# Performance work log

Measured on AMD Instinct MI355X. Metric: run time of the kernel, lower is better.

## Reference

```python
import jax, jax.numpy as jnp
from jax import lax

D_MODEL = 1024
BATCH = 8
SEQ = 4096
DEPTH = 2

GRID_W = 64
CTX_LEN = 256
N_EVEN = (DEPTH + 1) // 2
N_ODD = DEPTH // 2
RMS_EPS = 1e-6

HEAD_DIM = 64
CONV_CH = D_MODEL // 2
CONV_K = 3
ATT_Q_HEADS = (D_MODEL // 2) // HEAD_DIM
ATT_KV_HEADS = ATT_Q_HEADS // 4
ATT_GROUP = ATT_Q_HEADS // ATT_KV_HEADS
ATT_Q_DIM = ATT_Q_HEADS * HEAD_DIM
ATT_KV_DIM = ATT_KV_HEADS * HEAD_DIM
IN_SPLITS = (CONV_CH, 2 * CONV_CH, 3 * CONV_CH, 3 * CONV_CH + ATT_Q_DIM, 3 * CONV_CH + ATT_Q_DIM + ATT_KV_DIM)
IN_PROJ_DIM = 3 * CONV_CH + ATT_Q_DIM + 2 * ATT_KV_DIM
Q_BLOCK = 128
ATT_SCALE = HEAD_DIM ** -0.5
ROPE_THETA = 10000.0
ROPE_AXIS_DIM = HEAD_DIM // 2

RWKV_HEAD = 64
RWKV_HEADS = D_MODEL // RWKV_HEAD
DECAY_LORA = 64
ICLR_LORA = 64
GATE_LORA = 128
GN_EPS = 64e-5
L2_EPS = 1e-12

PEER_HEADS = 8
PEER_NKEYS = 128
PEER_EXPERTS = PEER_NKEYS * PEER_NKEYS
PEER_TOPK = 16
PEER_QDIM = 256
PEER_HALF = PEER_QDIM // 2
PEER_CHUNK = 128


def rms_norm(x, gain):
    xf = x.astype(jnp.float32)
    y = xf * lax.rsqrt(jnp.mean(xf * xf, axis=-1, keepdims=True) + RMS_EPS)
    return (y * gain.astype(jnp.float32)).astype(x.dtype)


def modulate(x, shift, scale):
    return x * (1 + scale) + shift


def rope_2d_tables(seq_len):
    t = jnp.arange(seq_len, dtype=jnp.int32)
    row = (t // GRID_W).astype(jnp.float32)
    col = (t % GRID_W).astype(jnp.float32)
    inv_freq = ROPE_THETA ** (-jnp.arange(0, ROPE_AXIS_DIM, 2, dtype=jnp.float32) / ROPE_AXIS_DIM)
    ang = jnp.concatenate([row[:, None] * inv_freq, col[:, None] * inv_freq], axis=-1)
    return jnp.cos(ang), jnp.sin(ang)


def apply_rope(x, cos, sin):
    shp = x.shape
    xf = x.astype(jnp.float32).reshape(shp[:-1] + (shp[-1] // 2, 2))
    x1, x2 = xf[..., 0], xf[..., 1]
    bshape = (cos.shape[0],) + (1,) * (x.ndim - 3) + (cos.shape[1],)
    c, s = cos.reshape(bshape), sin.reshape(bshape)
    out = jnp.stack([x1 * c - x2 * s, x1 * s + x2 * c], axis=-1)
    return out.reshape(shp).astype(x.dtype)


def short_conv(x, w):
    T = x.shape[1]
    pad = CONV_K // 2
    xp = jnp.pad(x, ((0, 0), (pad, pad), (0, 0)))
    return sum(xp[:, j:j + T] * w[j] for j in range(CONV_K))


def block_attention(q, k, v):
    B, T = q.shape[:2]
    nb = T // Q_BLOCK
    qb = jnp.moveaxis(q.reshape(B, nb, Q_BLOCK, ATT_KV_HEADS, ATT_GROUP, HEAD_DIM), 1, 0)

    def one_block(qblk):
        s = jnp.einsum('bqkgd,bskd->bkgqs', qblk, k, preferred_element_type=jnp.float32) * ATT_SCALE
        p = jax.nn.softmax(s, axis=-1).astype(v.dtype)
        return jnp.einsum('bkgqs,bskd->bqkgd', p, v)

    out = lax.map(one_block, qb)
    return jnp.moveaxis(out, 0, 1).reshape(B, T, ATT_Q_DIM)


def conv_attn_mixer(xn_c, xn_l, w_in, conv_w, q_gain, k_gain, w_out, rope_cos, rope_sin, need_ctx_out):
    B, S, _ = xn_l.shape
    L = xn_c.shape[1]
    h_l, gb_l, gc_l, q_l, k_l, v_l = jnp.split(xn_l @ w_in, IN_SPLITS, axis=-1)
    h_c, gb_c, gc_c, q_c, k_c, v_c = jnp.split(xn_c @ w_in, IN_SPLITS, axis=-1)
    k_l = apply_rope(rms_norm(k_l.reshape(B, S, ATT_KV_HEADS, HEAD_DIM), k_gain), rope_cos, rope_sin)
    k_c = rms_norm(k_c.reshape(B, L, ATT_KV_HEADS, HEAD_DIM), k_gain)
    v_l = v_l.reshape(B, S, ATT_KV_HEADS, HEAD_DIM)
    v_c = v_c.reshape(B, L, ATT_KV_HEADS, HEAD_DIM)
    q_l = apply_rope(rms_norm(q_l.reshape(B, S, ATT_Q_HEADS, HEAD_DIM), q_gain), rope_cos, rope_sin)
    att_l = block_attention(q_l.reshape(B, S, ATT_KV_HEADS, ATT_GROUP, HEAD_DIM),
                            jnp.concatenate([k_c, k_l], axis=1), jnp.concatenate([v_c, v_l], axis=1))
    conv_l = gb_l * short_conv(gc_l * h_l, conv_w)
    y_l = jnp.concatenate([conv_l, att_l], axis=-1) @ w_out
    y_c = None
    if need_ctx_out:
        q_c = rms_norm(q_c.reshape(B, L, ATT_Q_HEADS, HEAD_DIM), q_gain)
        att_c = block_attention(q_c.reshape(B, L, ATT_KV_HEADS, ATT_GROUP, HEAD_DIM), k_c, v_c)
        conv_c = gb_c * short_conv(gc_c * h_c, conv_w)
        y_c = jnp.concatenate([conv_c, att_c], axis=-1) @ w_out
    return y_l, y_c


def shift_latent(x):
    B, S, D = x.shape
    rows = S // GRID_W
    q = D // 4
    g = x.reshape(B, rows, GRID_W, D)
    left = jnp.pad(g[:, :, :-1, 0:q], ((0, 0), (0, 0), (1, 0), (0, 0)))
    right = jnp.pad(g[:, :, 1:, q:2 * q], ((0, 0), (0, 0), (0, 1), (0, 0)))
    up = jnp.pad(g[:, :-1, :, 2 * q:3 * q], ((0, 0), (1, 0), (0, 0), (0, 0)))
    down = jnp.pad(g[:, 1:, :, 3 * q:], ((0, 0), (0, 1), (0, 0), (0, 0)))
    return jnp.concatenate([left, right, up, down], axis=-1).reshape(B, S, D)


def shift_context(x):
    h = x.shape[-1] // 2
    prev = jnp.pad(x[:, :-1, :h], ((0, 0), (1, 0), (0, 0)))
    nxt = jnp.pad(x[:, 1:, h:], ((0, 0), (0, 1), (0, 0)))
    return jnp.concatenate([prev, nxt], axis=-1)


def _heads(t):
    return t.reshape(t.shape[0], t.shape[1], RWKV_HEADS, RWKV_HEAD)


def rwkv_project(xn, shifted, mu, w_r, w_k, w_v, g1, g2, k_k, k_a, w0, w1, w2, a0, a1, a2):
    f32 = jnp.float32
    xx = shifted - xn
    xr, xw, xk, xv, xa, xg = [xn + xx * mu[m] for m in range(6)]
    r = xr @ w_r
    k = xk @ w_k
    v = xv @ w_v
    g = jax.nn.sigmoid(xg @ g1) @ g2
    kk = _heads((k * k_k).astype(f32))
    kk = kk * lax.rsqrt(jnp.sum(kk * kk, axis=-1, keepdims=True) + L2_EPS)
    per_dir = []
    for d in range(2):
        logw = -jax.nn.softplus(-(w0[d] + jnp.tanh(xw @ w1[d]) @ w2[d]).astype(f32)) - 0.5
        decay = jnp.exp(-jnp.exp(logw))
        a = jax.nn.sigmoid((a0[d] + (xa @ a1[d]) @ a2[d]).astype(f32))
        kd = k.astype(f32) * (1 + (a - 1) * k_a)
        per_dir.append((_heads(decay), _heads(a), _heads(kd)))
    return _heads(r.astype(f32)), _heads(v.astype(f32)), g, kk, per_dir


def wkv_scan(r, decay, k, v, kk, a, state0, reverse, need_out):
    tm = lambda t: jnp.swapaxes(t, 0, 1)

    def step(S, inp):
        r_t, w_t, k_t, v_t, kk_t, a_t = inp
        sa = jnp.einsum('bhij,bhj->bhi', S, -kk_t)
        S = S * w_t[:, :, None, :] + sa[..., :, None] * (kk_t * a_t)[..., None, :] + v_t[..., :, None] * k_t[..., None, :]
        y = jnp.einsum('bhij,bhj->bhi', S, r_t) if need_out else None
        return S, y

    s_fin, ys = lax.scan(step, state0, (tm(r), tm(decay), tm(k), tm(v), tm(kk), tm(a)), reverse=reverse)
    return s_fin, (tm(ys) if need_out else None)


def rwkv7_bidir(xn_c, xn_l, mu, w_r, w_k, w_v, w_o, g1, g2, k_k, k_a, r_k, w0, w1, w2, a0, a1, a2, gn_w, gn_b, need_ctx_out):
    r_c, v_c, g_c, kk_c, dirs_c = rwkv_project(xn_c, shift_context(xn_c), mu, w_r, w_k, w_v, g1, g2, k_k, k_a, w0, w1, w2, a0, a1, a2)
    r_l, v_l, g_l, kk_l, dirs_l = rwkv_project(xn_l, shift_latent(xn_l), mu, w_r, w_k, w_v, g1, g2, k_k, k_a, w0, w1, w2, a0, a1, a2)
    B = xn_l.shape[0]
    state0 = jnp.zeros((B, RWKV_HEADS, RWKV_HEAD, RWKV_HEAD), jnp.float32)
    ys_l, ys_c = [], []
    for d, rev in enumerate((False, True)):
        dec_c, a_c, kd_c = dirs_c[d]
        s_ctx, y_cd = wkv_scan(r_c, dec_c, kd_c, v_c, kk_c, a_c, state0, rev, need_ctx_out)
        dec_l, a_l, kd_l = dirs_l[d]
        _, y_ld = wkv_scan(r_l, dec_l, kd_l, v_l, kk_l, a_l, s_ctx, rev, True)
        ys_l.append(y_ld)
        ys_c.append(y_cd)

    def readout(y_sum, r, v, g, k_sum):
        Bq, Tq = y_sum.shape[:2]
        mean = jnp.mean(y_sum, axis=-1, keepdims=True)
        var = jnp.mean(jnp.square(y_sum - mean), axis=-1, keepdims=True)
        yn = ((y_sum - mean) * lax.rsqrt(var + GN_EPS)).reshape(Bq, Tq, D_MODEL) * gn_w + gn_b
        bonus = (jnp.sum(r * k_sum * r_k, axis=-1, keepdims=True) * v).reshape(Bq, Tq, D_MODEL)
        return ((yn + bonus).astype(g.dtype) * g) @ w_o

    y_l = readout(ys_l[0] + ys_l[1], r_l, v_l, g_l, dirs_l[0][2] + dirs_l[1][2])
    y_c = None
    if need_ctx_out:
        y_c = readout(ys_c[0] + ys_c[1], r_c, v_c, g_c, dirs_c[0][2] + dirs_c[1][2])
    return y_l, y_c


def peer_ffn(xn, w_q, sub_keys, u_tab, v_tab):
    B, T, D = xn.shape
    chunks = xn.reshape(-1, PEER_CHUNK, D)

    def chunk_fn(xc):
        n = xc.shape[0]
        q = (xc @ w_q).reshape(n, PEER_HEADS, 2, PEER_HALF)
        s = jnp.einsum('nhpd,hpkd->nhpk', q, sub_keys, preferred_element_type=jnp.float32)
        s1, i1 = lax.top_k(s[:, :, 0], PEER_TOPK)
        s2, i2 = lax.top_k(s[:, :, 1], PEER_TOPK)
        cand_s = (s1[..., :, None] + s2[..., None, :]).reshape(n, PEER_HEADS, PEER_TOPK * PEER_TOPK)
        cand_i = (i1[..., :, None] * PEER_NKEYS + i2[..., None, :]).reshape(n, PEER_HEADS, PEER_TOPK * PEER_TOPK)
        top_s, pos = lax.top_k(cand_s, PEER_TOPK)
        idx = jnp.take_along_axis(cand_i, pos, axis=-1)
        gate = jax.nn.softmax(top_s, axis=-1)
        u = u_tab[idx]
        v = v_tab[idx]
        act = jax.nn.gelu(jnp.einsum('nd,nhkd->nhk', xc, u, preferred_element_type=jnp.float32), approximate=False)
        return jnp.einsum('nhk,nhkd->nd', (gate * act).astype(v.dtype), v)

    return lax.map(chunk_fn, chunks).reshape(B, T, D)


def setup_inputs(seed: int = 0) -> dict:
    key = jax.random.key(seed)
    ks = list(jax.random.split(key, 40))
    it = iter(ks)
    D = D_MODEL

    def nrm(shape, scale):
        return scale * jax.random.normal(next(it), shape, jnp.float32)

    inp = {}
    inp['x'] = nrm((BATCH, SEQ, D), 1.0)
    inp['c'] = nrm((BATCH, D), 1.0)
# ... rest of the reference not shown
```

## Files before the change

### kernel.hip

```cpp
#include <hip/hip_runtime.h>
#include <hip/hip_cooperative_groups.h>
#include <cstdio>
namespace cg = cooperative_groups;

#ifndef N_LAUNCH_MODE
#define N_LAUNCH_MODE 0
#endif

typedef unsigned short u16;
typedef unsigned char u8;
typedef __attribute__((ext_vector_type(8))) short bf16x8;
typedef __attribute__((ext_vector_type(16))) float f32x16;

#define NT 512
#define TTOK 34816
#define NLAT 32768
#define DM 1024
#define LDSS 72
#define LDS_BYTES 114688
#define NPHASE 22
#ifndef REPEAT_MASK
#define REPEAT_MASK 0
#endif
#ifndef PHASE_MASK
#define PHASE_MASK 0x3FFFFF
#endif

static constexpr size_t MiB = 1048576;
static constexpr size_t O_WIN = 0;
static constexpr size_t O_WOUT = O_WIN + 4718592;
static constexpr size_t O_WR = O_WOUT + 2097152;
static constexpr size_t O_WK = O_WR + 2097152;
static constexpr size_t O_WV = O_WK + 2097152;
static constexpr size_t O_WO = O_WV + 2097152;
static constexpr size_t O_G1 = O_WO + 2097152;
static constexpr size_t O_G2 = O_G1 + 262144;
static constexpr size_t O_W1 = O_G2 + 262144;
static constexpr size_t O_A1 = O_W1 + 262144;
static constexpr size_t O_W2 = O_A1 + 262144;
static constexpr size_t O_A2 = O_W2 + 262144;
static constexpr size_t O_WQ = O_A2 + 262144;
static constexpr size_t O_KEYS = O_WQ + 8388608;
static constexpr size_t O_MOD = O_KEYS + 1048576;
static constexpr size_t O_ROPE = O_MOD + 442368;
static constexpr size_t SZ = 68 * MiB;
static constexpr size_t O_A1R = 26 * MiB;
static constexpr size_t O_A2R = O_A1R + SZ;
static constexpr size_t O_A3R = O_A2R + SZ;
static constexpr size_t O_A4R = O_A3R + SZ;
static constexpr size_t O_A5R = O_A4R + SZ;
static constexpr size_t O_A6R = O_A5R + SZ;
static constexpr size_t O_A7R = O_A6R + SZ;
static constexpr size_t O_LORA = O_A7R;
static constexpr size_t O_BONUS = O_A7R + 26 * MiB;
static constexpr size_t WS_END = O_BONUS + 4 * MiB;
static constexpr size_t O_XN = O_A1R;
static constexpr size_t O_HGG = O_A2R;
static constexpr size_t O_Q = O_A2R + 102 * MiB;
static constexpr size_t O_KB = O_A4R;
static constexpr size_t O_VT = O_A4R + 9 * MiB;
static constexpr size_t O_PQ0 = O_A2R;
static constexpr size_t O_TAB0 = O_A5R;
static constexpr size_t O_IDX0 = O_A6R;
static constexpr size_t O_GATE0 = O_A6R + 17 * MiB;
static constexpr size_t O_HC = O_A6R + 34 * MiB;
static constexpr size_t O_COEF0 = O_A6R + 42 * MiB;
static constexpr size_t O_R = O_A2R, O_K = O_A3R, O_V = O_A4R;
static constexpr size_t O_WA0 = O_A5R, O_WA1 = O_A6R;
static constexpr size_t O_G = O_A1R;
static constexpr size_t O_Z = O_A2R;
static constexpr size_t O_TAB1 = O_A3R;
static constexpr size_t O_PQ1 = O_A5R;
static constexpr size_t O_IDX1 = O_A4R;
static constexpr size_t O_GATE1 = O_A4R + 17 * MiB;
static constexpr size_t O_COEF1 = O_A4R + 34 * MiB;

struct P {
  const float* in[35];
  float* out;
  char* ws;
  int ph_lo, ph_hi;
};

typedef __bf16 bf16x2_t __attribute__((ext_vector_type(2)));
typedef float f32x2_t __attribute__((ext_vector_type(2)));
__device__ __forceinline__ u16 f2bf(float f) {
  __bf16 b = (__bf16)f;
  return __builtin_bit_cast(u16, b);
}
__device__ __forceinline__ float bf2f(u16 h) { return __uint_as_float(((unsigned)h) << 16); }
__device__ __forceinline__ float bflo(unsigned w) { return __uint_as_float(w << 16); }
__device__ __forceinline__ float bfhi(unsigned w) { return __uint_as_float(w & 0xFFFF0000u); }
__device__ __forceinline__ unsigned pack2(float a, float b) { f32x2_t v = {a, b}; bf16x2_t r = __builtin_convertvector(v, bf16x2_t); return __builtin_bit_cast(unsigned, r); }

__device__ __forceinline__ int tid_() { int t = __builtin_amdgcn_workitem_id_x(); asm volatile("" : "+v"(t)); return t; }
template <int CTRL>
__device__ __forceinline__ float dppf(float v) {
  return __builtin_bit_cast(float, __builtin_amdgcn_update_dpp(0, __builtin_bit_cast(int, v), CTRL, 0xF, 0xF, true));
}
__device__ __forceinline__ float red8(float v) {
  v += dppf<0xB1>(v); v += dppf<0x4E>(v); v += dppf<0x141>(v); return v;
}
__device__ __forceinline__ float red16(float v) { v = red8(v); v += dppf<0x140>(v); return v; }
__device__ __forceinline__ float swapsum32(float a, float b) {
  auto r = __builtin_amdgcn_permlane32_swap(__float_as_uint(a), __float_as_uint(b), false, false);
  return __uint_as_float(r[0]) + __uint_as_float(r[1]);
}
__device__ __forceinline__ float swapsum16(float a, float b) {
  auto r = __builtin_amdgcn_permlane16_swap(__float_as_uint(a), __float_as_uint(b), false, false);
  return __uint_as_float(r[0]) + __uint_as_float(r[1]);
}
__device__ __forceinline__ float swapmax32(float a) {
  auto r = __builtin_amdgcn_permlane32_swap(__float_as_uint(a), __float_as_uint(a), false, false);
  return fmaxf(__uint_as_float(r[0]), __uint_as_float(r[1]));
}
__device__ __forceinline__ float swapmax16(float a) {
  auto r = __builtin_amdgcn_permlane16_swap(__float_as_uint(a), __float_as_uint(a), false, false);
  return fmaxf(__uint_as_float(r[0]), __uint_as_float(r[1]));
}
__device__ __forceinline__ float wave_sum(float v) {
  v = red16(v);
  v = swapsum16(v, v); v = swapsum32(v, v);
  return v;
}
__device__ __forceinline__ float sigmoidf_(float x) { return 1.f / (1.f + __expf(-x)); }

template <bool MIX, int OM, class Epi, class Dst>
__device__ __forceinline__ void gemm_tile(const u16* __restrict__ A, int lda, const float* __restrict__ mu,
                                          const u16* __restrict__ B, int ldb, int K, int row0, Epi epi, Dst dstf, u16* lds) {
  u16* sA = lds;
  u16* sB = lds + 256 * LDSS;
  const int tid = tid_(), lane = tid & 63, wave = tid >> 6;
  const int wm = wave & 3, wn = wave >> 2;
  const int r = lane & 31, h = lane >> 5;
  const int kc = tid & 7, lr = tid >> 3;
  f32x16 acc[2][2];
#pragma unroll
  for (int i = 0; i < 2; ++i)
#pragma unroll
    for (int j = 0; j < 2; ++j)
#pragma unroll
      for (int g = 0; g < 16; ++g) acc[i][j][g] = 0.f;
  uint4 pa0, pa1, pa2, pa3, ps0, ps1, ps2, ps3, pb0, pb1;
  ps0 = ps1 = ps2 = ps3 = make_uint4(0, 0, 0, 0);
  float4 m0 = make_float4(0, 0, 0, 0), m1 = m0;
  auto nbr = [&](int row, int kg) -> int {
    if (row < NLAT) {
      int t = row & 4095; int gc = t & 63, gr = t >> 6; int qd = kg >> 8;
      if (qd == 0) return gc > 0 ? row - 1 : -1;
      if (qd == 1) return gc < 63 ? row + 1 : -1;
      if (qd == 2) return gr > 0 ? row - 64 : -1;
      return gr < 63 ? row + 64 : -1;
    } else {
      int t = (row - NLAT) & 255;
      if (kg < 512) return t > 0 ? row - 1 : -1;
      return t < 255 ? row + 1 : -1;
    }
  };
  auto ldA = [&](int i, int k0, uint4& a, uint4& sx) {
    int row = row0 + lr + 64 * i;
    a = *(const uint4*)(A + (size_t)row * lda + k0 + kc * 8);
    if (MIX) {
      int nr = nbr(row, k0 + kc * 8);
      if (nr >= 0) sx = *(const uint4*)(A + (size_t)nr * lda + k0 + kc * 8);
      else sx = make_uint4(0, 0, 0, 0);
    }
  };
  auto gload = [&](int k0) {
    ldA(0, k0, pa0, ps0); ldA(1, k0, pa1, ps1); ldA(2, k0, pa2, ps2); ldA(3, k0, pa3, ps3);
    if (MIX) {
      m0 = *(const float4*)(mu + k0 + kc * 8);
      m1 = *(const float4*)(mu + k0 + kc * 8 + 4);
    }
    pb0 = *(const uint4*)(B + (size_t)lr * ldb + k0 + kc * 8);
    pb1 = *(const uint4*)(B + (size_t)(lr + 64) * ldb + k0 + kc * 8);
  };
  auto mixw = [&](unsigned x, unsigned s, float ma, float mb) -> unsigned {
    float x0 = bflo(x), x1 = bfhi(x), s0 = bflo(s), s1 = bfhi(s);
    return pack2(x0 + (s0 - x0) * ma, x1 + (s1 - x1) * mb);
  };
  auto stA = [&](int i, uint4 a, uint4 sx) {
    uint4 v = a;
    if (MIX) {
      v.x = mixw(a.x, sx.x, m0.x, m0.y);
      v.y = mixw(a.y, sx.y, m0.z, m0.w);
      v.z = mixw(a.z, sx.z, m1.x, m1.y);
      v.w = mixw(a.w, sx.w, m1.z, m1.w);
    }
    *(uint4*)(sA + (lr + 64 * i) * LDSS + kc * 8) = v;
  };
  auto lstore = [&]() {
    stA(0, pa0, ps0); stA(1, pa1, ps1); stA(2, pa2, ps2); stA(3, pa3, ps3);
    *(uint4*)(sB + lr * LDSS + kc * 8) = pb0;
    *(uint4*)(sB + (lr + 64) * LDSS + kc * 8) = pb1;
  };
  gload(0);
  for (int k0 = 0; k0 < K; k0 += 64) {
    lstore();
    __syncthreads();
    if (k0 + 64 < K) gload(k0 + 64);
#pragma unroll
    for (int kk = 0; kk < 4; ++kk) {
      bf16x8 af[2], bfr[2];
#pragma unroll
      for (int i = 0; i < 2; ++i) af[i] = *(const bf16x8*)(sA + (wm * 64 + i * 32 + r) * LDSS + kk * 16 + h * 8);
#pragma unroll
      for (int j = 0; j < 2; ++j) bfr[j] = *(const bf16x8*)(sB + (wn * 64 + j * 32 + r) * LDSS + kk * 16 + h * 8);
#pragma unroll
      for (int i = 0; i < 2; ++i)
#pragma unroll
        for (int j = 0; j < 2; ++j) {
          if (OM == 0) acc[i][j] = __builtin_amdgcn_mfma_f32_32x32x16_bf16(af[i], bfr[j], acc[i][j], 0, 0, 0);
          else acc[i][j] = __builtin_amdgcn_mfma_f32_32x32x16_bf16(bfr[j], af[i], acc[i][j], 0, 0, 0);
        }
    }
    __syncthreads();
  }
  if constexpr (OM == 0) {
#pragma unroll
    for (int i = 0; i < 2; ++i)
#pragma unroll
      for (int j = 0; j < 2; ++j)
#pragma unroll
        for (int g4 = 0; g4 < 4; ++g4) {
          int row = row0 + wm * 64 + i * 32 + 8 * g4 + 4 * h;
          int col = wn * 64 + j * 32 + r;
          epi(row, col, acc[i][j][g4 * 4 + 0], acc[i][j][g4 * 4 + 1], acc[i][j][g4 * 4 + 2], acc[i][j][g4 * 4 + 3]);
        }
  } else if constexpr (OM == 1) {
    u16* st = lds;
#pragma unroll
    for (int i = 0; i < 2; ++i)
#pragma unroll
      for (int j = 0; j < 2; ++j)
#pragma unroll
        for (int g4 = 0; g4 < 4; ++g4) {
          const int rl = wm * 64 + i * 32 + r, c0 = wn * 64 + j * 32 + 8 * g4 + 4 * h;
          uint2 o;
          o.x = pack2(epi(acc[i][j][g4 * 4 + 0], row0 + rl, c0 + 0), epi(acc[i][j][g4 * 4 + 1], row0 + rl, c0 + 1));
          o.y = pack2(epi(acc[i][j][g4 * 4 + 2], row0 + rl, c0 + 2), epi(acc[i][j][g4 * 4 + 3], row0 + rl, c0 + 3));
          *(uint2*)(st + rl * 136 + c0) = o;
        }
    __syncthreads();
#pragma unroll
    for (int q = 0; q < 8; ++q) {
      const int id = tid + NT * q, rl = id >> 4, c8 = id & 15;
      const uint4 v = *(const uint4*)(st + rl * 136 + c8 * 8);
      *(uint4*)(dstf(row0 + rl) + c8 * 8) = v;
    }
    __syncthreads();
  } else {
    u8* st = (u8*)lds;
#pragma unroll
    for (int i = 0; i < 2; ++i)
#pragma unroll
      for (int j = 0; j < 2; ++j)
#pragma unroll
        for (int g4 = 0; g4 < 4; ++g4) {
          const int rl = wm * 64 + i * 32 + r, c0 = wn * 64 + j * 32 + 8 * g4 + 4 * h;
          unsigned o = epi(acc[i][j][g4 * 4 + 0], row0 + rl, c0 + 0) | (epi(acc[i][j][g4 * 4 + 1], row0 + rl, c0 + 1) << 8) |
                       (epi(acc[i][j][g4 * 4 + 2], row0 + rl, c0 + 2) << 16) | (epi(acc[i][j][g4 * 4 + 3], row0 + rl, c0 + 3) << 24);
          *(unsigned*)(st + rl * 144 + c0) = o;
        }
    __syncthreads();
#pragma unroll
    for (int q = 0; q < 4; ++q) {
      const int id = tid + NT * q, rl = id >> 3, c16 = id & 7;
      const uint4 v = *(const uint4*)(st + rl * 144 + c16 * 16);
      *(uint4*)(dstf(row0 + rl, c16)) = v;
    }
    __syncthreads();
  }
}

template <bool MIX, class Epi, class Dst>
__device__ __forceinline__ void gemm_tile256(const u16* __restrict__ A, int lda, const float* __restrict__ mu,
                                             const u16* __restrict__ B, int ldb, int K, int row0, Epi epi, Dst dstf, u16* lds) {
  u16* sA = lds;
  u16* sB = lds + 256 * LDSS;
  const int tid = tid_(), lane = tid & 63, wave = tid >> 6;
  const int wm = wave & 1, wn = wave >> 1;
  const int r = lane & 31, h = lane >> 5;
  const int kc = tid & 7, lr = tid >> 3;
  f32x16 acc[4][2];
#pragma unroll
  for (int i = 0; i < 4; ++i)
#pragma unroll
    for (int j = 0; j < 2; ++j)
#pragma unroll
      for (int g = 0; g < 16; ++g) acc[i][j][g] = 0.f;
  uint4 pa0, pa1, pa2, pa3, ps0, ps1, ps2, ps3, pb0, pb1, pb2, pb3;
  ps0 = ps1 = ps2 = ps3 = make_uint4(0, 0, 0, 0);
  float4 m0 = make_float4(0, 0, 0, 0), m1 = m0;
  auto nbr = [&](int row, int kg) -> int {
    if (row < NLAT) {
      int t = row & 4095; int gc = t & 63, gr = t >> 6; int qd = kg >> 8;
      if (qd == 0) return gc > 0 ? row - 1 : -1;
      if (qd == 1) return gc < 63 ? row + 1 : -1;
      if (qd == 2) return gr > 0 ? row - 64 : -1;
      return gr < 63 ? row + 64 : -1;
    } else {
      int t = (row - NLAT) & 255;
      if (kg < 512) return t > 0 ? row - 1 : -1;
      return t < 255 ? row + 1 : -1;
    }
  };
  auto ldA = [&](int i, int k0, uint4& a, uint4& sx) {
    int row = row0 + lr + 64 * i;
    a = *(const uint4*)(A + (size_t)row * lda + k0 + kc * 8);
    if (MIX) {
      int nr = nbr(row, k0 + kc * 8);
      if (nr >= 0) sx = *(const uint4*)(A + (size_t)nr * lda + k0 + kc * 8);
      else sx = make_uint4(0, 0, 0, 0);
    }
  };
  auto gload = [&](int k0) {
    ldA(0, k0, pa0, ps0); ldA(1, k0, pa1, ps1); ldA(2, k0, pa2, ps2); ldA(3, k0, pa3, ps3);
    if (MIX) {
      m0 = *(const float4*)(mu + k0 + kc * 8);
      m1 = *(const float4*)(mu + k0 + kc * 8 + 4);
    }
    pb0 = *(const uint4*)(B + (size_t)lr * ldb + k0 + kc * 8);
    pb1 = *(const uint4*)(B + (size_t)(lr + 64) * ldb + k0 + kc * 8);
    pb2 = *(const uint4*)(B + (size_t)(lr + 128) * ldb + k0 + kc * 8);
    pb3 = *(const uint4*)(B + (size_t)(lr + 192) * ldb + k0 + kc * 8);
  };
  auto mixw = [&](unsigned x, unsigned s_, float ma, float mb) -> unsigned {
    float x0 = bflo(x), x1 = bfhi(x), s0 = bflo(s_), s1 = bfhi(s_);
    return pack2(x0 + (s0 - x0) * ma, x1 + (s1 - x1) * mb);
  };
  auto stA = [&](int i, uint4 a, uint4 sx) {
    uint4 v = a;
    if (MIX) {
      v.x = mixw(a.x, sx.x, m0.x, m0.y);
      v.y = mixw(a.y, sx.y, m0.z, m0.w);
      v.z = mixw(a.z, sx.z, m1.x, m1.y);
      v.w = mixw(a.w, sx.w, m1.z, m1.w);
    }
    *(uint4*)(sA + (lr + 64 * i) * LDSS + kc * 8) = v;
  };
  auto lstore = [&]() {
    stA(0, pa0, ps0); stA(1, pa1, ps1); stA(2, pa2, ps2); stA(3, pa3, ps3);
    *(uint4*)(sB + lr * LDSS + kc * 8) = pb0;
    *(uint4*)(sB + (lr + 64) * LDSS + kc * 8) = pb1;
    *(uint4*)(sB + (lr + 128) * LDSS + kc * 8) = pb2;
    *(uint4*)(sB + (lr + 192) * LDSS + kc * 8) = pb3;
  };
  gload(0);
  for (int k0 = 0; k0 < K; k0 += 64) {
    lstore();
    __syncthreads();
    if (k0 + 64 < K) gload(k0 + 64);
#pragma unroll
    for (int kk = 0; kk < 4; ++kk) {
      bf16x8 af[4], bfr[2];
#pragma unroll
      for (int i = 0; i < 4; ++i) af[i] = *(const bf16x8*)(sA + (wm * 128 + i * 32 + r) * LDSS + kk * 16 + h * 8);
#pragma unroll
      for (int j = 0; j < 2; ++j) bfr[j] = *(const bf16x8*)(sB + (wn * 64 + j * 32 + r) * LDSS + kk * 16 + h * 8);
#pragma unroll
      for (int i = 0; i < 4; ++i)
#pragma unroll
        for (int j = 0; j < 2; ++j) acc[i][j] = __builtin_amdgcn_mfma_f32_32x32x16_bf16(bfr[j], af[i], acc[i][j], 0, 0, 0);
    }
    __syncthreads();
  }
  u16* st = lds;
#pragma unroll
  for (int half = 0; half < 2; ++half) {
    if ((wn >> 1) == half) {
#pragma unroll
      for (int i = 0; i < 4; ++i)
#pragma unroll
        for (int j = 0; j < 2; ++j)
#pragma unroll
          for (int g4 = 0; g4 < 4; ++g4) {
            const int rl = wm * 128 + i * 32 + r, cl = (wn & 1) * 64 + j * 32 + 8 * g4 + 4 * h, c0 = half * 128 + cl;
            uint2 o;
            o.x = pack2(epi(acc[i][j][g4 * 4 + 0], row0 + rl, c0 + 0), epi(acc[i][j][g4 * 4 + 1], row0 + rl, c0 + 1));
            o.y = pack2(epi(acc[i][j][g4 * 4 + 2], row0 + rl, c0 + 2), epi(acc[i][j][g4 * 4 + 3], row0 + rl, c0 + 3));
            *(uint2*)(st + rl * 136 + cl) = o;
          }
    }
    __syncthreads();
#pragma unroll
    for (int q = 0; q < 8; ++q) {
      const int id = tid + NT * q, rl = id >> 4, c8 = id & 15;
      const uint4 v = *(const uint4*)(st + rl * 136 + c8 * 8);
      *(uint4*)(dstf(row0 + rl) + half * 128 + c8 * 8) = v;
    }
    __syncthreads();
  }
}

__constant__ int TJOBS[18][5] = {
    {8, 0, 1024, 2304, (int)O_WIN},
    {12, 0, 1024, 1024, (int)O_WOUT},
    {14, 0, 1024, 1024, (int)O_WR},
    {15, 0, 1024, 1024, (int)O_WK},
    {16, 0, 1024, 1024, (int)O_WV},
    {17, 0, 1024, 1024, (int)O_WO},
    {18, 0, 1024, 128, (int)O_G1},
    {19, 0, 128, 1024, (int)O_G2},
    {24, 0, 1024, 64, (int)O_W1},
    {24, 65536, 1024, 64, (int)(O_W1 + 131072)},
    {27, 0, 1024, 64, (int)O_A1},
    {27, 65536, 1024, 64, (int)(O_A1 + 131072)},
    {25, 0, 64, 1024, (int)O_W2},
    {25, 65536, 64, 1024, (int)(O_W2 + 131072)},
    {28, 0, 64, 1024, (int)O_A2},
    {28, 65536, 64, 1024, (int)(O_A2 + 131072)},
    {31, 0, 1024, 2048, (int)O_WQ},
    {31, 2097152, 1024, 2048, (int)(O_WQ + 4194304)},
};

__device__ __forceinline__ void convert_bf16(const float* __restrict__ src, u16* __restrict__ dst, size_t n) {
  size_t n4 = n >> 2;
  for (size_t i = (size_t)blockIdx.x * NT + tid_(); i < n4; i += (size_t)gridDim.x * NT) {
    float4 v = ((const float4*)src)[i];
    uint2 o; o.x = pack2(v.x, v.y); o.y = pack2(v.z, v.w);
    ((uint2*)dst)[i] = o;
  }
}

__device__ __forceinline__ void convert_tab_fp8(const float* __restrict__ U, const float* __restrict__ V, char* tab);
__device__ __forceinline__ void phase_prep(const P& p, char* lds) {
  const int tid = tid_();
  float* fl = (float*)lds;
  for (int task = blockIdx.x; task < 192; task += gridDim.x) {
    int l = task / 96, cg_ = task % 96;
    float* sv = fl;
    float* red = fl + 9216;
    for (int i = tid; i < 9216; i += NT) {
      int v = i >> 10, k = i & 1023;
      float x = v < 8 ? p.in[1][v * 1024 + k] : p.in[3][k];
      sv[i] = x / (1.f + __expf(-x));
    }
    __syncthreads();
    int col = cg_ * 64 + (tid & 63), kg = tid >> 6;
    float acc[9];
#pragma unroll
    for (int v = 0; v < 9; ++v) acc[v] = 0.f;
    const float* W = p.in[4] + (size_t)l * 1024 * 6144 + col;
    for (int k = kg * 128; k < kg * 128 + 128; ++k) {
      float w = W[(size_t)k * 6144];
#pragma unroll
      for (int v = 0; v < 9; ++v) acc[v] += sv[v * 1024 + k] * w;
    }
#pragma unroll
    for (int v = 0; v < 9; ++v) red[(kg * 9 + v) * 64 + (tid & 63)] = acc[v];
    __syncthreads();
    if (tid < 576) {
      int v = tid >> 6, c = tid & 63;
      float s = p.in[5][l * 6144 + cg_ * 64 + c];
#pragma unroll
      for (int g = 0; g < 8; ++g) s += red[(g * 9 + v) * 64 + c];
      ((float*)(p.ws + O_MOD))[(l * 9 + v) * 6144 + cg_ * 64 + c] = s;
    }
    __syncthreads();
  }
  {
    int base = 0;
    for (int j = 0; j < 18; ++j) {
      int K = TJOBS[j][2], N = TJOBS[j][3];
      int tk = K >> 6, tn = N >> 6, nt = tk * tn;
      const float* src = p.in[TJOBS[j][0]] + TJOBS[j][1];
      u16* dst = (u16*)(p.ws + (size_t)(unsigned)TJOBS[j][4]);
      int first = (blockIdx.x + gridDim.x - (base % gridDim.x)) % gridDim.x;
      for (int t = first; t < nt; t += gridDim.x) {
        int k0 = (t / tn) * 64, n0 = (t % tn) * 64;
#pragma unroll
        for (int rep = 0; rep < 8; ++rep) {
          int idx = tid + NT * rep; int i = idx >> 6, jj = idx & 63;
          fl[i * 65 + jj] = src[(size_t)(k0 + i) * N + n0 + jj];
        }
        __syncthreads();
        int n = tid >> 3, c8 = tid & 7;
        uint4 o;
        o.x = pack2(fl[(c8 * 8 + 0) * 65 + n], fl[(c8 * 8 + 1) * 65 + n]);
        o.y = pack2(fl[(c8 * 8 + 2) * 65 + n], fl[(c8 * 8 + 3) * 65 + n]);
        o.z = pack2(fl[(c8 * 8 + 4) * 65 + n], fl[(c8 * 8 + 5) * 65 + n]);
        o.w = pack2(fl[(c8 * 8 + 6) * 65 + n], fl[(c8 * 8 + 7) * 65 + n]);
        *(uint4*)(dst + (size_t)(n0 + n) * K + k0 + c8 * 8) = o;
        __syncthreads();
      }
      base += nt;
    }
  }
  convert_bf16(p.in[32], (u16*)(p.ws + O_KEYS), (size_t)2 * 8 * 2 * 128 * 128);
  convert_tab_fp8(p.in[33], p.in[34], p.ws + O_TAB0);
  if (blockIdx.x == 0) {
    float* rope = (float*)(p.ws + O_ROPE);
    for (int i = tid; i < 1024; i += NT) {
      int pos = i >> 4, f = i & 15;
      float inv = exp2f(-(float)f * (13.287712379549449f / 16.f));
      float ang = (float)pos * inv;
      rope[i * 2] = cosf(ang);
      rope[i * 2 + 1] = sinf(ang);
    }
  }
}

__device__ __forceinline__ void phase_norm(const P& p, const float* srcL, const float* srcC, const float* gain, int layer, int shift_idx,
                           int nrows, u16* dst) {
  const int lane = tid_() & 63;
  const int gw = blockIdx.x * 8 + (tid_() >> 6), nw = gridDim.x * 8;
  const float* mod = (const float*)(p.ws + O_MOD) + (size_t)layer * 9 * 6144;
  for (int row = gw; row < nrows; row += nw) {
    const float* src = row < NLAT ? srcL + (size_t)row * DM : srcC + (size_t)(row - NLAT) * DM;
    int mi = row < NLAT ? (row >> 12) : 8;
    const float* sh = mod + mi * 6144 + shift_idx * 1024;
    const float* sc = sh + 1024;
    float4 v[4];
    float ss = 0.f;
#pragma unroll
    for (int i = 0; i < 4; ++i) {
      v[i] = *(const float4*)(src + i * 256 + lane * 4);
      ss += v[i].x * v[i].x + v[i].y * v[i].y + v[i].z * v[i].z + v[i].w * v[i].w;
    }
    ss = wave_sum(ss);
    float rs = rsqrtf(ss * (1.f / 1024.f) + 1e-6f);
#pragma unroll
    for (int i = 0; i < 4; ++i) {
      int c = i * 256 + lane * 4;
      float4 g = *(const float4*)(gain + c);
      float4 s1 = *(const float4*)(sc + c);
      float4 s0 = *(const float4*)(sh + c);
      float a = v[i].x * rs * g.x * (1.f + s1.x) + s0.x;
      float b = v[i].y * rs * g.y * (1.f + s1.y) + s0.y;
      float cc = v[i].z * rs * g.z * (1.f + s1.z) + s0.z;
      float d = v[i].w * rs * g.w * (1.f + s1.w) + s0.w;
      uint2 o; o.x = pack2(a, b); o.y = pack2(cc, d);
      *(uint2*)(dst + (size_t)row * DM + c) = o;
    }
  }
}

__device__ __forceinline__ void phase_conv_qk(const P& p) {
  const u16* hgg = (const u16*)(p.ws + O_HGG);
  u16* mix = (u16*)(p.ws + O_XN);
  const float* cw = p.in[9];
  const size_t gt = (size_t)blockIdx.x * NT + tid_(), gn = (size_t)gridDim.x * NT;
  for (size_t it = gt; it < (size_t)TTOK * 64; it += gn) {
    int row = (int)(it >> 6), c0 = (int)(it & 63) * 8;
    int t, len;
    if (row < NLAT) { t = row & 4095; len = 4096; } else { t = (row - NLAT) & 255; len = 256; }
    float pm[8], pc[8], pp[8];
    {
      const u16* b = hgg + (size_t)row * 1536;
      uint4 hh = *(const uint4*)(b + c0), gc = *(const uint4*)(b + 1024 + c0);
      pc[0] = bflo(hh.x) * bflo(gc.x); pc[1] = bfhi(hh.x) * bfhi(gc.x);
      pc[2] = bflo(hh.y) * bflo(gc.y); pc[3] = bfhi(hh.y) * bfhi(gc.y);
      pc[4] = bflo(hh.z) * bflo(gc.z); pc[5] = bfhi(hh.z) * bfhi(gc.z);
      pc[6] = bflo(hh.w) * bflo(gc.w); pc[7] = bfhi(hh.w) * bfhi(gc.w);
    }
    if (t > 0) {
      const u16* b = hgg + (size_t)(row - 1) * 1536;
      uint4 hh = *(const uint4*)(b + c0), gc = *(const uint4*)(b + 1024 + c0);
      pm[0] = bflo(hh.x) * bflo(gc.x); pm[1] = bfhi(hh.x) * bfhi(gc.x);
      pm[2] = bflo(hh.y) * bflo(gc.y); pm[3] = bfhi(hh.y) * bfhi(gc.y);
      pm[4] = bflo(hh.z) * bflo(gc.z); pm[5] = bfhi(hh.z) * bfhi(gc.z);
      pm[6] = bflo(hh.w) * bflo(gc.w); pm[7] = bfhi(hh.w) * bfhi(gc.w);
    } else {
#pragma unroll
      for (int e = 0; e < 8; ++e) pm[e] = 0.f;
    }
    if (t < len - 1) {
      const u16* b = hgg + (size_t)(row + 1) * 1536;
      uint4 hh = *(const uint4*)(b + c0), gc = *(const uint4*)(b + 1024 + c0);
      pp[0] = bflo(hh.x) * bflo(gc.x); pp[1] = bfhi(hh.x) * bfhi(gc.x);
      pp[2] = bflo(hh.y) * bflo(gc.y); pp[3] = bfhi(hh.y) * bfhi(gc.y);
      pp[4] = bflo(hh.z) * bflo(gc.z); pp[5] = bfhi(hh.z) * bfhi(gc.z);
      pp[6] = bflo(hh.w) * bflo(gc.w); pp[7] = bfhi(hh.w) * bfhi(gc.w);
    } else {
#pragma unroll
      for (int e = 0; e < 8; ++e) pp[e] = 0.f;
    }
    uint4 gbv = *(const uint4*)(hgg + (size_t)row * 1536 + 512 + c0);
    float gb[8] = {bflo(gbv.x), bfhi(gbv.x), bflo(gbv.y), bfhi(gbv.y), bflo(gbv.z), bfhi(gbv.z), bflo(gbv.w), bfhi(gbv.w)};
    float o[8];
#pragma unroll
    for (int e = 0; e < 8; ++e)
      o[e] = gb[e] * (cw[c0 + e] * pm[e] + cw[512 + c0 + e] * pc[e] + cw[1024 + c0 + e] * pp[e]);
    uint4 ov; ov.x = pack2(o[0], o[1]); ov.y = pack2(o[2], o[3]); ov.z = pack2(o[4], o[5]); ov.w = pack2(o[6], o[7]);
    *(uint4*)(mix + (size_t)row * DM + c0) = ov;
  }
  u16* Q = (u16*)(p.ws + O_Q);
  u16* KBp = (u16*)(p.ws + O_KB);
  const float* rope = (const float*)(p.ws + O_ROPE);
  const size_t ngroups = (size_t)TTOK * 10;
  for (size_t it = gt; it < ngroups * 8; it += gn) {
    size_t grp = it >> 3; int sub = (int)(it & 7);
    int row = (int)(grp / 10), hd = (int)(grp % 10);
    u16* ptr; const float* gain;
    if (hd < 8) { ptr = Q + (size_t)row * 512 + hd * 64 + sub * 8; gain = p.in[10]; }
    else { ptr = KBp + (size_t)row * 128 + (hd - 8) * 64 + sub * 8; gain = p.in[11]; }
    uint4 v = *(const uint4*)ptr;
    float x[8] = {bflo(v.x), bfhi(v.x), bflo(v.y), bfhi(v.y), bflo(v.z), bfhi(v.z), bflo(v.w), bfhi(v.w)};
    float ss = 0.f;
#pragma unroll
    for (int e = 0; e < 8; ++e) ss += x[e] * x[e];
    ss = red8(ss);
    float rs = rsqrtf(ss * (1.f / 64.f) + 1e-6f);
#pragma unroll
    for (int e = 0; e < 8; ++e) x[e] = x[e] * rs * gain[sub * 8 + e];
    if (row < NLAT) {
      int t = row & 4095; int gr = t >> 6, gc = t & 63;
#pragma unroll
      for (int e = 0; e < 4; ++e) {
        int pi = sub * 4 + e;
        int pos = pi < 16 ? gr : gc; int f = pi & 15;
        float c = rope[(pos * 16 + f) * 2], s = rope[(pos * 16 + f) * 2 + 1];
        float a = x[2 * e], b = x[2 * e + 1];
        x[2 * e] = a * c - b * s;
        x[2 * e + 1] = a * s + b * c;
      }
    }
    uint4 ov; ov.x = pack2(x[0], x[1]); ov.y = pack2(x[2], x[3]); ov.z = pack2(x[4], x[5]); ov.w = pack2(x[6], x[7]);
    *(uint4*)ptr = ov;
  }
}

__device__ __forceinline__ void phase_attn(const P& p, char* lds) {
  u16* sK = (u16*)lds;
  u16* sV = sK + 64 * LDSS;
  const u16* Q = (const u16*)(p.ws + O_Q);
  const u16* KBp = (const u16*)(p.ws + O_KB);
  const u16* VT = (const u16*)(p.ws + O_VT);
  u16* mix = (u16*)(p.ws + O_XN);
  const int tid = tid_(), lane = tid & 63, wave = tid >> 6;
  const int r = lane & 31, h = lane >> 5;
  const float cs = 0.125f * 1.4426950408889634f;
  for (int item = blockIdx.x; item < 1088; item += gridDim.x) {
    int b, qh, qrow0, nkt;
    if (item < 1024) { b = item >> 7; qh = (item >> 4) & 7; qrow0 = b * 4096 + (item & 15) * 256; nkt = 68; }
    else { int i2 = item - 1024; b = i2 >> 3; qh = i2 & 7; qrow0 = NLAT + b * 256; nkt = 4; }
    const int kvh = qh >> 2;
    const int qrow = qrow0 + wave * 32 + r;
    bf16x8 qf[4];
#pragma unroll
    for (int kk = 0; kk < 4; ++kk) qf[kk] = *(const bf16x8*)(Q + (size_t)qrow * 512 + qh * 64 + kk * 16 + h * 8);
    f32x16 o[2];
#pragma unroll
    for (int g = 0; g < 16; ++g) { o[0][g] = 0.f; o[1][g] = 0.f; }
    float m = -INFINITY, l = 0.f;
    const int lkey = tid >> 3, lch = tid & 7;
    uint4 ka, va;
    auto gl = [&](int kt) {
      int pos = kt * 64 + lkey;
      int krow = pos < 256 ? NLAT + b * 256 + pos : b * 4096 + pos - 256;
      ka = *(const uint4*)(KBp + (size_t)krow * 128 + kvh * 64 + lch * 8);
      va = *(const uint4*)(VT + ((size_t)((b * 2 + kvh) * 64 + lkey)) * 4352 + kt * 64 + lch * 8);
    };
    gl(0);
    for (int kt = 0; kt < nkt; ++kt) {
      *(uint4*)(sK + lkey * LDSS + lch * 8) = ka;
      *(uint4*)(sV + lkey * LDSS + lch * 8) = va;
      __syncthreads();
      if (kt + 1 < nkt) gl(kt + 1);
      f32x16 s[2];
#pragma unroll
      for (int g = 0; g < 16; ++g) { s[0][g] = 0.f; s[1][g] = 0.f; }
#pragma unroll
      for (int kb = 0; kb < 2; ++kb)
#pragma unroll
        for (int kk = 0; kk < 4; ++kk) {
// ... 812 lines not shown
```

Measured before the change: 7.165 ms.

## Double-buffer LDS tiles and prefetch MFMA fragments in GEMM main loops

Both GEMM tile routines now keep two LDS buffers, so the store of the next K-slab happens mid-iteration into the alternate buffer. This removes one __syncthreads per iteration and overlaps the global-to-LDS store with the MFMA work. Register fragments for the next kk step are loaded ahead of the current MFMAs to hide LDS read latency. The cost is more LDS (the LDS_BYTES allocation grows) and more registers, which may reduce occupancy in a kernel that is apparently persistent or cooperative.

Result: faster. 7.020 ms (-2.0%).

```diff
diff --git a/kernel.hip b/kernel.hip
--- a/kernel.hip
+++ b/kernel.hip
@@ -17,7 +17,7 @@
 #define NLAT 32768
 #define DM 1024
 #define LDSS 72
-#define LDS_BYTES 114688
+#define LDS_BYTES 149504
 #define NPHASE 22
 #ifndef REPEAT_MASK
 #define REPEAT_MASK 0
@@ -179,6 +179,7 @@
     float x0 = bflo(x), x1 = bfhi(x), s0 = bflo(s), s1 = bfhi(s);
     return pack2(x0 + (s0 - x0) * ma, x1 + (s1 - x1) * mb);
   };
+  int bo = 0;
   auto stA = [&](int i, uint4 a, uint4 sx) {
     uint4 v = a;
     if (MIX) {
@@ -187,25 +188,37 @@
       v.z = mixw(a.z, sx.z, m1.x, m1.y);
       v.w = mixw(a.w, sx.w, m1.z, m1.w);
     }
-    *(uint4*)(sA + (lr + 64 * i) * LDSS + kc * 8) = v;
+    *(uint4*)(sA + bo + (lr + 64 * i) * LDSS + kc * 8) = v;
   };
   auto lstore = [&]() {
     stA(0, pa0, ps0); stA(1, pa1, ps1); stA(2, pa2, ps2); stA(3, pa3, ps3);
-    *(uint4*)(sB + lr * LDSS + kc * 8) = pb0;
-    *(uint4*)(sB + (lr + 64) * LDSS + kc * 8) = pb1;
+    *(uint4*)(sB + bo + lr * LDSS + kc * 8) = pb0;
+    *(uint4*)(sB + bo + (lr + 64) * LDSS + kc * 8) = pb1;
   };
+  constexpr int BUFE = (256 + 128) * LDSS;
   gload(0);
+  bo = 0; lstore();
+  if (64 < K) gload(64);
+  __syncthreads();
   for (int k0 = 0; k0 < K; k0 += 64) {
-    lstore();
-    __syncthreads();
-    if (k0 + 64 < K) gload(k0 + 64);
+    const int co = ((k0 >> 6) & 1) * BUFE;
+    bf16x8 af[2], bfr[2], naf[2], nbf[2];
+#pragma unroll
+    for (int i = 0; i < 2; ++i) af[i] = *(const bf16x8*)(sA + co + (wm * 64 + i * 32 + r) * LDSS + h * 8);
+#pragma unroll
+    for (int j = 0; j < 2; ++j) bfr[j] = *(const bf16x8*)(sB + co + (wn * 64 + j * 32 + r) * LDSS + h * 8);
 #pragma unroll
     for (int kk = 0; kk < 4; ++kk) {
-      bf16x8 af[2], bfr[2];
-#pragma unroll
-      for (int i = 0; i < 2; ++i) af[i] = *(const bf16x8*)(sA + (wm * 64 + i * 32 + r) * LDSS + kk * 16 + h * 8);
-#pragma unroll
-      for (int j = 0; j < 2; ++j) bfr[j] = *(const bf16x8*)(sB + (wn * 64 + j * 32 + r) * LDSS + kk * 16 + h * 8);
+      if (kk == 2 && k0 + 64 < K) {
+        bo = BUFE - co; lstore();
+        if (k0 + 128 < K) gload(k0 + 128);
+      }
+      if (kk < 3) {
+#pragma unroll
+        for (int i = 0; i < 2; ++i) naf[i] = *(const bf16x8*)(sA + co + (wm * 64 + i * 32 + r) * LDSS + (kk + 1) * 16 + h * 8);
+#pragma unroll
+        for (int j = 0; j < 2; ++j) nbf[j] = *(const bf16x8*)(sB + co + (wn * 64 + j * 32 + r) * LDSS + (kk + 1) * 16 + h * 8);
+      }
 #pragma unroll
       for (int i = 0; i < 2; ++i)
 #pragma unroll
@@ -213,6 +226,12 @@
           if (OM == 0) acc[i][j] = __builtin_amdgcn_mfma_f32_32x32x16_bf16(af[i], bfr[j], acc[i][j], 0, 0, 0);
           else acc[i][j] = __builtin_amdgcn_mfma_f32_32x32x16_bf16(bfr[j], af[i], acc[i][j], 0, 0, 0);
         }
+      if (kk < 3) {
+#pragma unroll
+        for (int i = 0; i < 2; ++i) af[i] = naf[i];
+#pragma unroll
+        for (int j = 0; j < 2; ++j) bfr[j] = nbf[j];
+      }
     }
     __syncthreads();
   }
@@ -329,6 +348,7 @@
     float x0 = bflo(x), x1 = bfhi(x), s0 = bflo(s_), s1 = bfhi(s_);
     return pack2(x0 + (s0 - x0) * ma, x1 + (s1 - x1) * mb);
   };
+  int bo = 0;
   auto stA = [&](int i, uint4 a, uint4 sx) {
     uint4 v = a;
     if (MIX) {
@@ -337,31 +357,49 @@
       v.z = mixw(a.z, sx.z, m1.x, m1.y);
       v.w = mixw(a.w, sx.w, m1.z, m1.w);
     }
-    *(uint4*)(sA + (lr + 64 * i) * LDSS + kc * 8) = v;
+    *(uint4*)(sA + bo + (lr + 64 * i) * LDSS + kc * 8) = v;
   };
   auto lstore = [&]() {
     stA(0, pa0, ps0); stA(1, pa1, ps1); stA(2, pa2, ps2); stA(3, pa3, ps3);
-    *(uint4*)(sB + lr * LDSS + kc * 8) = pb0;
-    *(uint4*)(sB + (lr + 64) * LDSS + kc * 8) = pb1;
-    *(uint4*)(sB + (lr + 128) * LDSS + kc * 8) = pb2;
-    *(uint4*)(sB + (lr + 192) * LDSS + kc * 8) = pb3;
+    *(uint4*)(sB + bo + lr * LDSS + kc * 8) = pb0;
+    *(uint4*)(sB + bo + (lr + 64) * LDSS + kc * 8) = pb1;
+    *(uint4*)(sB + bo + (lr + 128) * LDSS + kc * 8) = pb2;
+    *(uint4*)(sB + bo + (lr + 192) * LDSS + kc * 8) = pb3;
   };
+  constexpr int BUFE = 2 * 256 * LDSS;
   gload(0);
+  bo = 0; lstore();
+  if (64 < K) gload(64);
+  __syncthreads();
   for (int k0 = 0; k0 < K; k0 += 64) {
-    lstore();
-    __syncthreads();
-    if (k0 + 64 < K) gload(k0 + 64);
+    const int co = ((k0 >> 6) & 1) * BUFE;
+    bf16x8 af[4], bfr[2], naf[4], nbf[2];
+#pragma unroll
+    for (int i = 0; i < 4; ++i) af[i] = *(const bf16x8*)(sA + co + (wm * 128 + i * 32 + r) * LDSS + h * 8);
+#pragma unroll
+    for (int j = 0; j < 2; ++j) bfr[j] = *(const bf16x8*)(sB + co + (wn * 64 + j * 32 + r) * LDSS + h * 8);
 #pragma unroll
     for (int kk = 0; kk < 4; ++kk) {
-      bf16x8 af[4], bfr[2];
-#pragma unroll
-      for (int i = 0; i < 4; ++i) af[i] = *(const bf16x8*)(sA + (wm * 128 + i * 32 + r) * LDSS + kk * 16 + h * 8);
-#pragma unroll
-      for (int j = 0; j < 2; ++j) bfr[j] = *(const bf16x8*)(sB + (wn * 64 + j * 32 + r) * LDSS + kk * 16 + h * 8);
+      if (kk == 2 && k0 + 64 < K) {
+        bo = BUFE - co; lstore();
+        if (k0 + 128 < K) gload(k0 + 128);
+      }
+      if (kk < 3) {
+#pragma unroll
+        for (int i = 0; i < 4; ++i) naf[i] = *(const bf16x8*)(sA + co + (wm * 128 + i * 32 + r) * LDSS + (kk + 1) * 16 + h * 8);
+#pragma unroll
+        for (int j = 0; j < 2; ++j) nbf[j] = *(const bf16x8*)(sB + co + (wn * 64 + j * 32 + r) * LDSS + (kk + 1) * 16 + h * 8);
+      }
 #pragma unroll
       for (int i = 0; i < 4; ++i)
 #pragma unroll
         for (int j = 0; j < 2; ++j) acc[i][j] = __builtin_amdgcn_mfma_f32_32x32x16_bf16(bfr[j], af[i], acc[i][j], 0, 0, 0);
+      if (kk < 3) {
+#pragma unroll
+        for (int i = 0; i < 4; ++i) af[i] = naf[i];
+#pragma unroll
+        for (int j = 0; j < 2; ++j) bfr[j] = nbf[j];
+      }
     }
     __syncthreads();
   }
```
